# Kernel optimization log

Measured on AMD Instinct MI355X. Metric: run time of the kernel, lower is better.

The kernel has to match this reference:

```python
import math
import jax, jax.numpy as jnp
from jax import lax
import numpy as np


D_MODEL = 2048
BATCH = 2
SEQ = 16384
DEPTH = 1

HEAD_DIM = 128
NSA_HEADS = 8
NSA_KV_GROUPS = 2
NSA_HPG = NSA_HEADS // NSA_KV_GROUPS
CMP_LEN = 32
CMP_STRIDE = 16
SEL_LEN = 64
SEL_TOPK = 16
WINDOW = 512
CMP_HIDDEN = 256
NSA_Q_BLOCK = 64
NSA_WIDTH = NSA_HEADS * HEAD_DIM
DIFF_HEADS = 4
DIFF_V_DIM = 2 * HEAD_DIM
DIFF_Q_BLOCK = 128
DIFF_WIDTH = DIFF_HEADS * DIFF_V_DIM
REL_BUCKETS = 32
REL_MAX_EXACT = 16
REL_MAX_DIST = 128
N_BIAS_HEADS = NSA_HEADS + DIFF_HEADS
D_FF = -(-8 * D_MODEL // (3 * 256)) * 256

EPS = 1e-6
NEG = -1e30
BIG = 1e30

SPLIT_SIZES = (
    NSA_HEADS * HEAD_DIM,
    NSA_KV_GROUPS * HEAD_DIM,
    NSA_KV_GROUPS * HEAD_DIM,
    NSA_KV_GROUPS * HEAD_DIM,
    NSA_KV_GROUPS * HEAD_DIM,
    NSA_KV_GROUPS * HEAD_DIM,
    NSA_KV_GROUPS * HEAD_DIM,
    NSA_HEADS * 3,
    DIFF_HEADS * 2 * HEAD_DIM,
    DIFF_HEADS * 2 * HEAD_DIM,
    DIFF_HEADS * DIFF_V_DIM,
    2 * D_MODEL,
)
D_IN_PROJ = int(sum(SPLIT_SIZES))
SPLIT_POINTS = tuple(int(v) for v in np.cumsum(SPLIT_SIZES)[:-1])


def rms_norm(x, g):
    xf = x.astype(jnp.float32)
    y = xf * lax.rsqrt(jnp.mean(xf * xf, axis=-1, keepdims=True) + EPS)
    return (y * g.astype(jnp.float32)).astype(x.dtype)


def masked_softmax(logits, mask):
    z = jnp.where(mask, logits, NEG)
    m = jnp.max(z, axis=-1, keepdims=True)
    e = jnp.where(mask, jnp.exp(z - m), 0.0)
    return e / jnp.maximum(jnp.sum(e, axis=-1, keepdims=True), 1e-30)


def t5_bucket(rel):
    n = jnp.maximum(rel, 0)
    nf = jnp.maximum(n, 1).astype(jnp.float32)
    large = REL_MAX_EXACT + (jnp.log(nf / REL_MAX_EXACT) / math.log(REL_MAX_DIST / REL_MAX_EXACT)
                             * (REL_BUCKETS - REL_MAX_EXACT)).astype(jnp.int32)
    large = jnp.minimum(large, REL_BUCKETS - 1)
    return jnp.where(n < REL_MAX_EXACT, n, large)


def compress_blocks(kv, pe, w1, w2):
    B, G, S, D = kv.shape
    halves = kv.reshape(B, G, S // CMP_STRIDE, CMP_STRIDE, D)
    nxt = jnp.pad(halves[:, :, 1:], ((0, 0), (0, 0), (0, 1), (0, 0), (0, 0)))
    blocks = jnp.concatenate([halves, nxt], axis=3) + pe
    hid = jax.nn.gelu(blocks.reshape(B, G, S // CMP_STRIDE, CMP_LEN * D) @ w1)
    return hid @ w2


def nsa_mixer(q, k_cmp, v_cmp, k_slc, v_slc, k_win, v_win, gates, table_nsa):
    B, G, P, S, D = q.shape
    scale = D ** -0.5
    n_cmp = S // CMP_STRIDE
    n_sel = S // SEL_LEN
    top_n = min(SEL_TOPK, n_sel)
    r_m = SEL_LEN // CMP_STRIDE
    r_n = CMP_LEN // CMP_STRIDE
    overlap = [sum(1 for m in range(r_m) for n in range(r_n) if m + n == s)
               for s in range(r_m + r_n - 1)]
    k_blk = k_slc.reshape(B, G, n_sel, SEL_LEN, D)
    v_blk = v_slc.reshape(B, G, n_sel, SEL_LEN, D)
    wpad = ((0, 0), (0, 0), (WINDOW, 0), (0, 0))
    k_wp = jnp.pad(k_win, wpad)
    v_wp = jnp.pad(v_win, wpad)
    c_end = jnp.arange(n_cmp, dtype=jnp.int32) * CMP_STRIDE + CMP_LEN - 1
    blk_ids = jnp.arange(n_sel, dtype=jnp.int32)
    sel_off = jnp.arange(SEL_LEN, dtype=jnp.int32)
    bi = jnp.arange(B)[:, None, None, None]
    gi = jnp.arange(G)[None, :, None, None]
    gi5 = gi[..., None]
    span = NSA_Q_BLOCK + WINDOW

    def block(i):
        t0 = i * NSA_Q_BLOCK
        tpos = t0 + jnp.arange(NSA_Q_BLOCK, dtype=jnp.int32)
        qb = lax.dynamic_slice_in_dim(q, t0, NSA_Q_BLOCK, axis=3)
        gb = lax.dynamic_slice_in_dim(gates, t0, NSA_Q_BLOCK, axis=3)
        rel_c = tpos[:, None] - c_end[None, :]
        bias_c = jnp.transpose(table_nsa[t5_bucket(rel_c)], (2, 3, 0, 1)).astype(jnp.float32)
        s_c = jnp.einsum('bgpqd,bgcd->bgpqc', qb, k_cmp).astype(jnp.float32) * scale + bias_c
        p_c = masked_softmax(s_c, rel_c >= 0)
        o_c = jnp.einsum('bgpqc,bgcd->bgpqd', p_c.astype(v_cmp.dtype), v_cmp)
        imp = jnp.pad(p_c.sum(axis=2), ((0, 0), (0, 0), (0, 0), (0, len(overlap) - 1)))
        p_slc = sum(w * imp[..., s: s + n_cmp: r_m] for s, w in enumerate(overlap))
        j_t = (tpos // SEL_LEN)[:, None]
        forced = (blk_ids == 0) | (blk_ids == j_t) | (blk_ids == j_t - 1)
        score = jnp.where(forced, BIG, jnp.where(blk_ids > j_t, NEG, p_slc))
        _, idx = lax.top_k(score, top_n)
        ks = k_blk[bi, gi, idx]
        vs = v_blk[bi, gi, idx]
        spos = idx[..., None] * SEL_LEN + sel_off
        rel_s = tpos[:, None, None] - spos
        bias_s = jnp.moveaxis(table_nsa[t5_bucket(rel_s), gi5], -1, 2).astype(jnp.float32)
        s_s = jnp.einsum('bgpqd,bgqnld->bgpqnl', qb, ks).astype(jnp.float32) * scale + bias_s
        m_sel = top_n * SEL_LEN
        p_s = masked_softmax(s_s.reshape(B, G, P, NSA_Q_BLOCK, m_sel),
                             (rel_s >= 0).reshape(B, G, 1, NSA_Q_BLOCK, m_sel))
        o_s = jnp.einsum('bgpqm,bgqmd->bgpqd', p_s.astype(vs.dtype),
                         vs.reshape(B, G, NSA_Q_BLOCK, m_sel, D))
        kwb = lax.dynamic_slice_in_dim(k_wp, t0, span, axis=2)
        vwb = lax.dynamic_slice_in_dim(v_wp, t0, span, axis=2)
        wpos = t0 - WINDOW + jnp.arange(span, dtype=jnp.int32)
        rel_w = tpos[:, None] - wpos[None, :]
        mask_w = (rel_w >= 0) & (rel_w < WINDOW) & (wpos[None, :] >= 0)
        bias_w = jnp.transpose(table_nsa[t5_bucket(rel_w)], (2, 3, 0, 1)).astype(jnp.float32)
        s_w = jnp.einsum('bgpqd,bgkd->bgpqk', qb, kwb).astype(jnp.float32) * scale + bias_w
        p_w = masked_softmax(s_w, mask_w)
        o_w = jnp.einsum('bgpqk,bgkd->bgpqd', p_w.astype(vwb.dtype), vwb)
        return gb[..., 0:1] * o_c + gb[..., 1:2] * o_s + gb[..., 2:3] * o_w

    out = lax.map(block, jnp.arange(S // NSA_Q_BLOCK, dtype=jnp.int32))
    return out.transpose(1, 0, 4, 2, 3, 5).reshape(B, S, G * P * D)


def diff_mixer(q1, q2, k1, k2, v, lam, table_diff):
    B, H, S, D = q1.shape
    scale = D ** -0.5
    kpos = jnp.arange(S, dtype=jnp.int32)

    def block(i):
        t0 = i * DIFF_Q_BLOCK
        tpos = t0 + jnp.arange(DIFF_Q_BLOCK, dtype=jnp.int32)
        rel = tpos[:, None] - kpos[None, :]
        mask = rel >= 0
        bias = jnp.transpose(table_diff[t5_bucket(rel)], (2, 0, 1)).astype(jnp.float32)
        q1b = lax.dynamic_slice_in_dim(q1, t0, DIFF_Q_BLOCK, axis=2)
        q2b = lax.dynamic_slice_in_dim(q2, t0, DIFF_Q_BLOCK, axis=2)
        a1 = masked_softmax(jnp.einsum('bhqd,bhkd->bhqk', q1b, k1).astype(jnp.float32) * scale + bias, mask)
        a2 = masked_softmax(jnp.einsum('bhqd,bhkd->bhqk', q2b, k2).astype(jnp.float32) * scale + bias, mask)
        a = a1 - lam * a2
        return jnp.einsum('bhqk,bhkd->bhqd', a.astype(v.dtype), v)

    out = lax.map(block, jnp.arange(S // DIFF_Q_BLOCK, dtype=jnp.int32))
    return out.transpose(1, 2, 0, 3, 4).reshape(B, H, S, v.shape[-1])


def setup_inputs(seed: int = 0) -> dict:
    key = jax.random.key(seed)
    ks = jax.random.split(key, 24)

    def nrm(k, shape, scale):
        return jax.random.normal(k, shape, jnp.float32) * scale

    kvin = CMP_LEN * HEAD_DIM
    return {
        'x': nrm(ks[0], (BATCH, SEQ, D_MODEL), 1.0),
        'norm_mix_g': 1.0 + nrm(ks[1], (DEPTH, D_MODEL), 0.02),
        'w_in': nrm(ks[2], (DEPTH, D_MODEL, D_IN_PROJ), D_MODEL ** -0.5),
        'cmp_pe_k': nrm(ks[3], (DEPTH, CMP_LEN, HEAD_DIM), 0.1),
        'cmp_pe_v': nrm(ks[4], (DEPTH, CMP_LEN, HEAD_DIM), 0.1),
        'cmp_w1_k': nrm(ks[5], (DEPTH, kvin, CMP_HIDDEN), kvin ** -0.5),
        'cmp_w2_k': nrm(ks[6], (DEPTH, CMP_HIDDEN, HEAD_DIM), CMP_HIDDEN ** -0.5),
        'cmp_w1_v': nrm(ks[7], (DEPTH, kvin, CMP_HIDDEN), kvin ** -0.5),
        'cmp_w2_v': nrm(ks[8], (DEPTH, CMP_HIDDEN, HEAD_DIM), CMP_HIDDEN ** -0.5),
        'diff_lq1': nrm(ks[9], (DEPTH, HEAD_DIM), 0.1),
        'diff_lk1': nrm(ks[10], (DEPTH, HEAD_DIM), 0.1),
        'diff_lq2': nrm(ks[11], (DEPTH, HEAD_DIM), 0.1),
        'diff_lk2': nrm(ks[12], (DEPTH, HEAD_DIM), 0.1),
        'diff_head_g': 1.0 + nrm(ks[13], (DEPTH, DIFF_HEADS, DIFF_V_DIM), 0.02),
        'w_up_nsa': nrm(ks[14], (DEPTH, NSA_WIDTH, D_MODEL), NSA_WIDTH ** -0.5),
        'w_up_diff': nrm(ks[15], (DEPTH, DIFF_WIDTH, D_MODEL), DIFF_WIDTH ** -0.5),
        'w_out': nrm(ks[16], (DEPTH, D_MODEL, D_MODEL), D_MODEL ** -0.5),
        'norm_ff_g': 1.0 + nrm(ks[17], (DEPTH, D_MODEL), 0.02),
        'w_ff_in': nrm(ks[18], (DEPTH, D_MODEL, 2 * D_FF), D_MODEL ** -0.5),
        'w_ff_out': nrm(ks[19], (DEPTH, D_FF, D_MODEL), D_FF ** -0.5),
        'rel_bias_table': nrm(ks[20], (REL_BUCKETS, N_BIAS_HEADS), 0.1),
        'norm_final_g': 1.0 + nrm(ks[21], (D_MODEL,), 0.02),
    }


def reference(x, norm_mix_g, w_in, cmp_pe_k, cmp_pe_v, cmp_w1_k, cmp_w2_k, cmp_w1_v, cmp_w2_v,
              diff_lq1, diff_lk1, diff_lq2, diff_lk2, diff_head_g, w_up_nsa, w_up_diff, w_out,
              norm_ff_g, w_ff_in, w_ff_out, rel_bias_table, norm_final_g):
    B, S, _ = x.shape
    G, P, HD = NSA_KV_GROUPS, NSA_HPG, HEAD_DIM
    table_nsa = rel_bias_table[:, :NSA_HEADS].reshape(REL_BUCKETS, G, P)
    table_diff = rel_bias_table[:, NSA_HEADS:]

    def groups(t, n):
        return t.reshape(B, S, n, -1).transpose(0, 2, 1, 3)

    for l in range(DEPTH):
        h = rms_norm(x, norm_mix_g[l])
        proj = h @ w_in[l]
        (q_n, kc, vc, ksl, vsl, kw, vw, g_n, q_d, k_d, v_d, g_m) = jnp.split(proj, SPLIT_POINTS, axis=-1)
        q_n = q_n.reshape(B, S, G, P, HD).transpose(0, 2, 3, 1, 4)
        k_cmp = compress_blocks(groups(kc, G), cmp_pe_k[l], cmp_w1_k[l], cmp_w2_k[l])
        v_cmp = compress_blocks(groups(vc, G), cmp_pe_v[l], cmp_w1_v[l], cmp_w2_v[l])
        nsa_gates = jax.nn.sigmoid(g_n.reshape(B, S, G, P, 3).transpose(0, 2, 3, 1, 4))
        o_nsa = nsa_mixer(q_n, k_cmp, v_cmp, groups(ksl, G), groups(vsl, G),
                          groups(kw, G), groups(vw, G), nsa_gates, table_nsa)
        q_d = q_d.reshape(B, S, DIFF_HEADS, 2, HD)
        k_d = k_d.reshape(B, S, DIFF_HEADS, 2, HD)
        q1 = q_d[:, :, :, 0].transpose(0, 2, 1, 3)
        q2 = q_d[:, :, :, 1].transpose(0, 2, 1, 3)
# ... rest of the reference not shown
```

## Files before the change

kernel.hip:

```cpp
#include <hip/hip_runtime.h>
#include <hip/hip_cooperative_groups.h>
#include <cstdio>
#include <cstdint>
namespace cg = cooperative_groups;

#ifndef MK_N_LAUNCHES
#define MK_N_LAUNCHES 1
#endif
#define CMP_IN_P4 1
#define DUP_MASK 0x0

#define LAS __attribute__((address_space(3)))
typedef unsigned short bf16_t;
typedef short bf16x8 __attribute__((ext_vector_type(8)));
typedef short s16x4 __attribute__((ext_vector_type(4)));
typedef float f32x4 __attribute__((ext_vector_type(4)));
typedef float f32x16 __attribute__((ext_vector_type(16)));
typedef unsigned u32x4 __attribute__((ext_vector_type(4)));
typedef unsigned u32x2 __attribute__((ext_vector_type(2)));

constexpr int SEQ = 16384, NBATCH = 2, TOK = NBATCH * SEQ, DM = 2048, DFF = 5632, HD = 128;
constexpr int NPROJ_SRC = 9752, NPROJ = 9984;
constexpr int KCROWS = SEQ + 16;
constexpr float SM_SCALE = 0.08838834764831845f;
// ... 306 lines not shown
};
}

namespace att {
constexpr int D = 128, NW = 8, QBLK = 32, KVBLK = 64, QB = NW * QBLK;
constexpr int SHM_V = KVBLK * D * 2, SHM_K = KVBLK * D * 2;
constexpr int LDS_TB = 2 * SHM_V + 2 * SHM_K + NW * 64 * 4;
constexpr int LDS_TBX = LDS_TB + 12 * 128 * 4;
constexpr int TBXN = 544, TBX0 = 320;
constexpr int LDS_SEL = LDS_TBX + 12 * TBXN * 4;
constexpr int LDS_PSLC = LDS_TB + 12 * 128 * 4;
constexpr int BAND = 113;
constexpr float THR = 8.f;
#define KSWZ(row, colB) ((row) * 256 + ((colB) ^ (((row) & 7) << 4)))
#define SBAR() __builtin_amdgcn_sched_barrier(0)
__device__ __forceinline__ int v_st(int k, int c) { const int kk = (k & ~0xC) | ((k & 4) << 1) | ((k & 8) >> 1); return ((kk >> 3) * 4 + (c >> 5)) * 512 + ((kk & 7) * 32 + (c & 31)) * 2; }
__device__ __forceinline__ int v_rd_base(int lane) { return ((lane & 3) << 3) | (((lane >> 2) & 3) << 6) | (((lane >> 4) & 1) << 5) | (((lane >> 5) & 1) << 8); }
constexpr int v_rd_off(int d0, int ks, int half) { return d0 * 512 + ks * 4096 + half * 2048; }
__device__ __forceinline__ int crow(int r, int hi) { return (r & 3) + 8 * (r >> 2) + 4 * hi; }
__device__ __forceinline__ bf16x8 load8(const bf16_t* p) { return *reinterpret_cast<const bf16x8*>(p); }

__device__ __forceinline__ void bias_mask_tile(f32x16& p0, f32x16& p1, int dq, unsigned W, const float* tbx) {
    const float NEG = -__builtin_inff();
    const float* bp = tbx + (dq - 63);
#pragma unroll
    for (int r = 0; r < 16; ++r) {
        const int c = (r & 3) + 8 * (r >> 2);
        const unsigned r0 = (unsigned)(dq - c), r1 = (unsigned)(dq - c - 32);
        const float b0 = bp[63 - c], b1 = bp[31 - c];
        p0[r] = r0 >= W ? NEG : p0[r] + b0;
        p1[r] = r1 >= W ? NEG : p1[r] + b1;
        if ((r & 3) == 3) __builtin_amdgcn_sched_barrier(0);
    }
}
__device__ __forceinline__ void mask_tile(f32x16& p0, f32x16& p1, int dq, unsigned W) {
    const float NEG = -__builtin_inff();
#pragma unroll
    for (int r = 0; r < 16; ++r) {
        const int c = (r & 3) + 8 * (r >> 2);
        if ((unsigned)(dq - c) >= W) p0[r] = NEG;
        if ((unsigned)(dq - c - 32) >= W) p1[r] = NEG;
    }
}
__device__ __forceinline__ void partialSM(f32x16& p0, f32x16& p1, float& m_reg, float& mn, float& alpha) {
    float pmax = p0[0];
#pragma unroll
    for (int r = 1; r < 16; ++r) pmax = fmaxf(pmax, p0[r]);
#pragma unroll
    for (int r = 0; r < 16; ++r) pmax = fmaxf(pmax, p1[r]);
    { auto rr = __builtin_amdgcn_permlane32_swap(__float_as_uint(pmax), __float_as_uint(pmax), false, false);
      pmax = fmaxf(__uint_as_float(rr[0]), __uint_as_float(rr[1])); }
    constexpr float C2 = 1.4426950408889634f * SM_SCALE;
    if (__builtin_expect(__all((pmax - m_reg) * SM_SCALE <= THR), 1)) { mn = m_reg; alpha = 1.f; }
    else { mn = fmaxf(m_reg, pmax); alpha = __builtin_amdgcn_exp2f((m_reg - mn) * C2); m_reg = mn; }
    const float mnL = -mn * C2;
#pragma unroll
    for (int r = 0; r < 16; ++r) p0[r] = fmaf(p0[r], C2, mnL);
#pragma unroll
    for (int r = 0; r < 16; ++r) p1[r] = fmaf(p1[r], C2, mnL);
#pragma unroll
    for (int r = 0; r < 16; ++r) p0[r] = __builtin_amdgcn_exp2f(p0[r]);
}
#define PK4(P, B_, OUT) do { unsigned a0 = cvtpk(P[B_+0], P[B_+1]), a1 = cvtpk(P[B_+2], P[B_+3]);                          \
        unsigned b0 = cvtpk(P[B_+4], P[B_+5]), b1 = cvtpk(P[B_+6], P[B_+7]);                                             \
        auto r0 = __builtin_amdgcn_permlane32_swap(a0, b0, false, false); auto r1 = __builtin_amdgcn_permlane32_swap(a1, b1, false, false); \
        u32x4 w = {r0[0], r1[0], r0[1], r1[1]}; OUT = *reinterpret_cast<bf16x8*>(&w); } while (0)
__device__ __forceinline__ void finishSM(f32x16& p0, f32x16& p1, float alpha, float& l_reg, bf16x8& pa0, bf16x8& pa1, bf16x8& pa2, bf16x8& pa3) {
#pragma unroll
    for (int r = 0; r < 16; ++r) p1[r] = __builtin_amdgcn_exp2f(p1[r]);
    float ps = 0;
#pragma unroll
    for (int r = 0; r < 16; ++r) ps += p0[r];
#pragma unroll
    for (int r = 0; r < 16; ++r) ps += p1[r];
    { auto rr = __builtin_amdgcn_permlane32_swap(__float_as_uint(ps), __float_as_uint(ps), false, false);
      ps = __uint_as_float(rr[0]) + __uint_as_float(rr[1]); }
    l_reg = l_reg * alpha + ps;
    PK4(p0, 0, pa0); PK4(p0, 8, pa1); PK4(p1, 0, pa2); PK4(p1, 8, pa3);
}
template <int KB, bool SK>
__device__ __forceinline__ void qkt(f32x16& p0, f32x16& p1, const char* K_lds, int r32, int hi, const bf16x8* qr, bool act) {
    if (SK && !act) return;
    p0 = f32x16{}; p1 = f32x16{};
    __builtin_amdgcn_s_setprio(1);
    const char* kb[4];
#pragma unroll
    for (int dd = 0; dd < 4; ++dd) kb[dd] = K_lds + KB * SHM_K + KSWZ(r32, (dd * 16 + hi * 8) * 2);
#pragma unroll
    for (int d0 = 0; d0 < 8; ++d0) { const char* a = kb[d0 & 3] + (d0 >> 2) * 128;
        bf16x8 b0 = *reinterpret_cast<const bf16x8*>(a);
        bf16x8 b1 = *reinterpret_cast<const bf16x8*>(a + 32 * 256);
        p0 = __builtin_amdgcn_mfma_f32_32x32x16_bf16(b0, qr[d0], p0, 0, 0, 0);
        p1 = __builtin_amdgcn_mfma_f32_32x32x16_bf16(b1, qr[d0], p1, 0, 0, 0); }
    __builtin_amdgcn_s_setprio(0);
}
template <int VB, bool SK>
__device__ __forceinline__ void pv_tile(f32x16* o, int vb0, bf16x8 pa0, bf16x8 pa1, bf16x8 pa2, bf16x8 pa3, bool act) {
    if (SK && !act) return;
#define TRRD(dst, off) asm volatile("ds_read_b64_tr_b16 %0, %1 offset:%2" : "=&v"(dst) : "v"(vb0), "i"(off) : "memory")
#define PV_D0(d0) do { s16x4 l0, l1, l2, l3, h0, h1, h2, h3; constexpr int b_ = VB * SHM_V + v_rd_off(d0, 0, 0); \
        TRRD(l0, b_); TRRD(h0, b_ + 2048); TRRD(l1, b_ + 4096); TRRD(h1, b_ + 6144); TRRD(l2, b_ + 8192); TRRD(h2, b_ + 10240); TRRD(l3, b_ + 12288); TRRD(h3, b_ + 14336); \
        asm volatile("s_waitcnt lgkmcnt(0)" ::: "memory"); SBAR();   \
        o[d0] = __builtin_amdgcn_mfma_f32_32x32x16_bf16(pa0, (bf16x8){l0[0], l0[1], l0[2], l0[3], h0[0], h0[1], h0[2], h0[3]}, o[d0], 0, 0, 0);   \
        o[d0] = __builtin_amdgcn_mfma_f32_32x32x16_bf16(pa1, (bf16x8){l1[0], l1[1], l1[2], l1[3], h1[0], h1[1], h1[2], h1[3]}, o[d0], 0, 0, 0);   \
        o[d0] = __builtin_amdgcn_mfma_f32_32x32x16_bf16(pa2, (bf16x8){l2[0], l2[1], l2[2], l2[3], h2[0], h2[1], h2[2], h2[3]}, o[d0], 0, 0, 0);   \
        o[d0] = __builtin_amdgcn_mfma_f32_32x32x16_bf16(pa3, (bf16x8){l3[0], l3[1], l3[2], l3[3], h3[0], h3[1], h3[2], h3[3]}, o[d0], 0, 0, 0); } while (0)
    __builtin_amdgcn_s_setprio(1); PV_D0(0); PV_D0(1); PV_D0(2); PV_D0(3); __builtin_amdgcn_s_setprio(0);
#undef PV_D0
#undef TRRD
}

__device__ __forceinline__ void pv_tile2(f32x16* o, f32x16* o2, int vb0, bf16x8 pa0, bf16x8 pa1, bf16x8 pa2, bf16x8 pa3) {
#define TRRD(dst, off) asm volatile("ds_read_b64_tr_b16 %0, %1 offset:%2" : "=&v"(dst) : "v"(vb0), "i"(off) : "memory")
#define PV2_D0(d0) do { s16x4 l0, l1, l2, l3, h0, h1, h2, h3, L0, L1, L2, L3, H0, H1, H2, H3; constexpr int b_ = v_rd_off(d0, 0, 0), c_ = SHM_V + v_rd_off(d0, 0, 0); \
        TRRD(l0, b_); TRRD(h0, b_ + 2048); TRRD(L0, c_); TRRD(H0, c_ + 2048); TRRD(l1, b_ + 4096); TRRD(h1, b_ + 6144); TRRD(L1, c_ + 4096); TRRD(H1, c_ + 6144); \
        TRRD(l2, b_ + 8192); TRRD(h2, b_ + 10240); TRRD(L2, c_ + 8192); TRRD(H2, c_ + 10240); TRRD(l3, b_ + 12288); TRRD(h3, b_ + 14336); TRRD(L3, c_ + 12288); TRRD(H3, c_ + 14336); \
        asm volatile("s_waitcnt lgkmcnt(0)" ::: "memory"); SBAR();   \
        o[d0]  = __builtin_amdgcn_mfma_f32_32x32x16_bf16(pa0, (bf16x8){l0[0], l0[1], l0[2], l0[3], h0[0], h0[1], h0[2], h0[3]}, o[d0], 0, 0, 0);   \
        o2[d0] = __builtin_amdgcn_mfma_f32_32x32x16_bf16(pa0, (bf16x8){L0[0], L0[1], L0[2], L0[3], H0[0], H0[1], H0[2], H0[3]}, o2[d0], 0, 0, 0);  \
        o[d0]  = __builtin_amdgcn_mfma_f32_32x32x16_bf16(pa1, (bf16x8){l1[0], l1[1], l1[2], l1[3], h1[0], h1[1], h1[2], h1[3]}, o[d0], 0, 0, 0);   \
        o2[d0] = __builtin_amdgcn_mfma_f32_32x32x16_bf16(pa1, (bf16x8){L1[0], L1[1], L1[2], L1[3], H1[0], H1[1], H1[2], H1[3]}, o2[d0], 0, 0, 0);  \
        o[d0]  = __builtin_amdgcn_mfma_f32_32x32x16_bf16(pa2, (bf16x8){l2[0], l2[1], l2[2], l2[3], h2[0], h2[1], h2[2], h2[3]}, o[d0], 0, 0, 0);   \
        o2[d0] = __builtin_amdgcn_mfma_f32_32x32x16_bf16(pa2, (bf16x8){L2[0], L2[1], L2[2], L2[3], H2[0], H2[1], H2[2], H2[3]}, o2[d0], 0, 0, 0);  \
        o[d0]  = __builtin_amdgcn_mfma_f32_32x32x16_bf16(pa3, (bf16x8){l3[0], l3[1], l3[2], l3[3], h3[0], h3[1], h3[2], h3[3]}, o[d0], 0, 0, 0);   \
        o2[d0] = __builtin_amdgcn_mfma_f32_32x32x16_bf16(pa3, (bf16x8){L3[0], L3[1], L3[2], L3[3], H3[0], H3[1], H3[2], H3[3]}, o2[d0], 0, 0, 0); } while (0)
    __builtin_amdgcn_s_setprio(1); PV2_D0(0); PV2_D0(1); PV2_D0(2); PV2_D0(3); __builtin_amdgcn_s_setprio(0);
#undef PV2_D0
#undef TRRD
}

struct BlockRef { const bf16_t* Q; const bf16_t* K; const bf16_t* V; bf16_t* O; int P0; const float* tb; const unsigned* sel; const bf16_t* V2; bf16_t* O2; };
struct Seam { bf16x8 qr[8]; bf16x8 st_v0, st_v1, st_k0, st_k1; };
__device__ __forceinline__ int swa_jlo(int P0, int W) { const int lowk = P0 - W + 1; return lowk > 0 ? lowk / KVBLK : 0; }
#define ROW(p, k0, rr) ((const bf16_t*)((const char*)((p) + (size_t)((k0) + ((rr) - sr)) * D) + loff))
#define VMW() asm volatile("s_waitcnt vmcnt(0)" ::: "memory")
#define VMWN(n) asm volatile("s_waitcnt vmcnt(%0)" :: "i"(n) : "memory")
#define SLOAD_H(Kp, Vp, k0) do { S.st_v0 = load8(ROW(Vp, k0, sr)); S.st_v1 = load8(ROW(Vp, k0, 32 + sr));              \
                         S.st_k0 = load8(ROW(Kp, k0, sr)); S.st_k1 = load8(ROW(Kp, k0, 32 + sr)); } while (0)
#define SWRITE_HK(bf) do { *(bf16x8*)(K_lds + (bf) * SHM_K + kws) = S.st_k0; *(bf16x8*)(K_lds + (bf) * SHM_K + kws + 32 * 256) = S.st_k1; } while (0)
#define SWRITE_HV(bf) do { *(bf16x8*)(V_lds + (bf) * SHM_V + vst0) = S.st_v0; *(bf16x8*)(V_lds + (bf) * SHM_V + vst1) = S.st_v1; } while (0)
#define SWRITE_H(bf) do { SWRITE_HV(bf); SWRITE_HK(bf); } while (0)
template <int MODE> __device__ __forceinline__ int mode_w() { return MODE == 1 ? 512 : (1 << 30); }
template <int MODE> __device__ __forceinline__ size_t qrow_off(int wid, int r) { return MODE == 2 ? ((size_t)(r >> 3) * SEQ + wid * 8 + (r & 7)) * D : (size_t)(wid * QBLK + r) * D; }
__device__ __forceinline__ void sel_stage(const BlockRef& b, char* lds, int par, int wid) {
    const int tid = wid * 64 + lane_id();
    if (tid < 128) { const u32x4 w = *(const u32x4*)(b.sel + (size_t)(b.P0 + (tid >> 1)) * 8 + (tid & 1) * 4);
        *(u32x4*)(lds + LDS_SEL + par * 2048 + (tid >> 1) * 32 + (tid & 1) * 16) = w; }
}
template <int MODE>
__device__ __forceinline__ void attn_prime(const BlockRef& cur, char* lds, Seam& S, int par, const int wid) {
    const int W = mode_w<MODE>();
    const int lane = lane_id(), tid = wid * 64 + lane, r32 = lane & 31, hi = lane >> 5;
    const int sr = tid >> 4, sc = (tid & 15) * 8, kws = KSWZ(sr, sc * 2); char* K_lds = lds + 2 * SHM_V;
    const unsigned loff = (unsigned)(sr * D + sc) * 2u;
    const int kb0 = swa_jlo(cur.P0, W) * KVBLK;
#pragma unroll
    for (int d0 = 0; d0 < 8; ++d0) S.qr[d0] = load8(cur.Q + qrow_off<MODE>(wid, r32) + d0 * 16 + hi * 8);
    if (MODE == 2) sel_stage(cur, lds, par, wid);
    SLOAD_H(cur.K, cur.V, kb0); VMW(); SWRITE_HK(0);
    __syncthreads();
}
template <int MODE>
__device__ __forceinline__ void attn_block(const BlockRef& cur, const BlockRef& nxt, char* lds, Seam& S, int par, const int wid) {
    constexpr bool SK = MODE == 2;
    const int W = mode_w<MODE>();
    const int lane = lane_id(), tid = wid * 64 + lane, r32 = lane & 31, hi = lane >> 5;
    const int j_lo = swa_jlo(cur.P0, W);
    constexpr int WROWS = MODE == 2 ? 8 : QBLK, BROWS = MODE == 2 ? 64 : QB;
    const int j_hi = (cur.P0 + BROWS - 1) / KVBLK + 1;
    const int NT = j_hi - j_lo;
    const int kbn = swa_jlo(nxt.P0, W) * KVBLK;
    const int qlo = cur.P0 + wid * WROWS, qm = qlo + (MODE == 2 ? (r32 & 7) : r32) - 4 * hi;
    char* V_lds = lds; char* K_lds = lds + 2 * SHM_V;
    float* ws = (float*)(lds + 2 * SHM_V + 2 * SHM_K) + wid * 64; float* li_l = ws, * al_l = ws + 32;
    const float* tb = cur.tb + (MODE == 2 ? (r32 >> 3) * TBXN : 0);
    const unsigned* selrow = (const unsigned*)(lds + LDS_SEL + par * 2048) + (wid * 8 + (r32 & 7)) * 8;
    unsigned selw = 0u;
    float m_reg = -1e30f, l_reg = 0; f32x16 o[4] = {};
    const int sr = tid >> 4, sc = (tid & 15) * 8, vst0 = v_st(sr, sc), vst1 = v_st(32 + sr, sc), kws = KSWZ(sr, sc * 2);
    const unsigned loff = (unsigned)(sr * D + sc) * 2u;
    const int vb0 = (int)(uintptr_t)V_lds + v_rd_base(lane);
    const bf16_t* Kh = cur.K; const bf16_t* Vh = cur.V;
#define RESC(a) do { if (__any((a) < 1.f)) { if (hi == 0) al_l[r32] = (a); asm volatile("s_waitcnt lgkmcnt(0)" ::: "memory");              \
                     for (int d_ = 0; d_ < 4; ++d_) for (int r = 0; r < 16; ++r) o[d_][r] *= al_l[crow(r, hi)]; } } while (0)
#define KBASE(t) ((j_lo + (t)) * KVBLK)
#define GEOACT(t) (KBASE(t) <= qlo + WROWS - 1 && KBASE(t) + KVBLK - 1 >= qlo - W + 1)
#define SETACT(actX, bitX, t) do { if (MODE == 2) { const int j_ = j_lo + (t); if ((j_ & 31) == 0 || (t) == 0) selw = selrow[j_ >> 5]; \
                                   actX = GEOACT(t) && __any(((selw >> (j_ & 31)) & 1u) != 0u); } else { actX = GEOACT(t); } } while (0)
#define MASKT(P0_, P1_, actX, bitX, t) do { const int kb_ = KBASE(t); if (!SK || actX) {                                             \
        if (kb_ + KVBLK - 1 + BAND > qlo) bias_mask_tile(P0_, P1_, qm - kb_, (unsigned)W, tb);                                        \
        else if (MODE == 1 && kb_ <= qlo + WROWS - 1 - W) mask_tile(P0_, P1_, qm - kb_, (unsigned)W);                                  \
        if (MODE == 2) { if (((selw >> ((j_lo + (t)) & 31)) & 1u) == 0u) { const float NEG_ = -__builtin_inff(); _Pragma("unroll") for (int r_ = 0; r_ < 16; ++r_) { P0_[r_] = NEG_; P1_[r_] = NEG_; } } } } } while (0)
    constexpr int NQL = 8;
#define SEAM_K0() do { VMWN(NQL); SWRITE_HK(0); SBAR(); } while (0)
    f32x16 pA0, pA1, pB0, pB1; float mnA, mnB, alA, alB; bf16x8 pa0, pa1, pa2, pa3;
    bool actA = true, actB = true; unsigned bitA = 1u, bitB = 1u;
    SWRITE_HV(0); SBAR();
    if (NT > 1) { SLOAD_H(Kh, Vh, KBASE(1)); }
    SETACT(actA, bitA, 0);
    SBAR(); qkt<0, SK>(pA0, pA1, K_lds, r32, hi, S.qr, actA);
    if (!SK || actA) { MASKT(pA0, pA1, actA, bitA, 0); partialSM(pA0, pA1, m_reg, mnA, alA); } else alA = 1.f;
    if (NT > 1) { VMW(); SWRITE_H(1); }
    __syncthreads();
#define HALF_STEP(PX0, PX1, mnX, alX, actX, bitX, PY0, PY1, alY, actY, t, KB, VB, SB) do {                                    \
        SETACT(actX, bitX, t);                                                                                                \
        SBAR(); qkt<KB, SK>(PX0, PX1, K_lds, r32, hi, S.qr, actX);                                                            \
        if (!SK || actY) finishSM(PY0, PY1, alY, l_reg, pa0, pa1, pa2, pa3); SBAR();                                          \
        if ((t) + 1 < NT) { SLOAD_H(Kh, Vh, KBASE((t) + 1)); SBAR(); }                                                        \
        pv_tile<VB, SK>(o, vb0, pa0, pa1, pa2, pa3, actY);                                                                    \
// ... 477 lines not shown
        }
        for (int m = gw; m < TOK; m += NGW) rms_row<true>(x + (size_t)m * DM, args.in[I_NMG], XN + (size_t)m * DM, lane);
        for (int o = gw; o < 512; o += NGW) {
            const int kv = o >> 8, n = o & 255; const float* pe = args.in[kv ? I_PEV : I_PEK]; const float* w1 = args.in[kv ? I_W1V : I_W1K];
            float s = 0.f; for (int k = lane; k < 4096; k += 64) s += pe[k] * w1[(size_t)k * 256 + n];
            s = wave_sum(s); if (lane == 0) ((float*)(ws + (kv ? WS_BV : WS_BK)))[n] = s;
        }
        if (bx == 0 && tid < 32) ((unsigned*)ws)[tid] = 0u;
        { const int gt = bx * 512 + tid;
          if (gt < 2048) { const int slab = gt >> 8, off = (gt & 255) * 8; bf16_t* p = (bf16_t*)(ws + (slab < 4 ? WS_KC : WS_VC)) + ((size_t)(slab & 3) * KCROWS + SEQ) * 128 + off;
              *(u32x4*)p = (u32x4){0u, 0u, 0u, 0u}; } }
    }
    SEAM(0);
#ifdef EXTRA_SYNCS
    for (int es = 0; es < EXTRA_SYNCS; ++es) cg::this_grid().sync();
#endif
    REPS(1) if (IN(1)) {
        if (rep_) cg::this_grid().sync();
        pg8::Gemm g{XN, (const bf16_t*)(ws + WS_WIN), TOK, NPROJ, DM, DM, TOK / 256, 0};
        pg8::StaticOrder S; S.init(TOK, NPROJ, G, bx);
        pg8::EpiProj E{ws};
        pg8::gemm_phase(ldsl, g, S, E, wave);
    }
    SEAM(1);
    REPS(2) if (IN(2) && !CMP_IN_P4) {
        if (rep_) cg::this_grid().sync();
        for (int kv = 0; kv < 2; ++kv) {
            pg8::Gemm g{(const bf16_t*)(ws + (kv ? WS_VC : WS_KC)), (const bf16_t*)(ws + (kv ? WS_W1V : WS_W1K)), 4096, 256, 4096, 2048, 4, (size_t)KCROWS * 128};
            pg8::StaticOrder S; S.init(4096, 256, G, (bx + 128 * kv) % G);
            pg8::EpiCmp1 E{(bf16_t*)(ws + (kv ? WS_HV : WS_HK)), (const float*)(ws + (kv ? WS_BV : WS_BK))};
            pg8::gemm_phase(ldsl, g, S, E, wave);
        }
    }
    if (!CMP_IN_P4) SEAM(2);
    REPS(3) if (IN(3) && !CMP_IN_P4) {
        if (rep_) cg::this_grid().sync();
        for (int kv = 0; kv < 2; ++kv) {
            pg8::Gemm g{(const bf16_t*)(ws + (kv ? WS_HV : WS_HK)), (const bf16_t*)(ws + (kv ? WS_W2V : WS_W2K)), 4096, 256, 256, 256, 16, 0};
            pg8::StaticOrder S; S.init(4096, 256, G, (bx + 128 * kv) % G);
            pg8::EpiCmp2 E{(bf16_t*)(ws + (kv ? WS_VCMP : WS_KCMP))};
            pg8::gemm_phase(ldsl, g, S, E, wave);
        }
    }
    if (!CMP_IN_P4) SEAM(3);
    REPS(4) if (IN(4)) {
        if (rep_) cg::this_grid().sync();
        if (CMP_IN_P4) {
            for (int u = bx; u < 32; u += G) {
                const int kv = u >> 4, pm = u & 15;
                {
                    const bf16_t* A = (const bf16_t*)(ws + (kv ? WS_VC : WS_KC)) + (size_t)(pm >> 2) * KCROWS * 128 + (size_t)(pm & 3) * 256 * 2048;
                    pg8::Gemm g{A, (const bf16_t*)(ws + (kv ? WS_W1V : WS_W1K)), 256, 256, 4096, 2048, 1, 0};
                    pg8::StaticOrder S; S.init(256, 256, 1, 0);
                    pg8::EpiCmp1 E{(bf16_t*)(ws + (kv ? WS_HV : WS_HK)) + (size_t)pm * 256 * 256, (const float*)(ws + (kv ? WS_BV : WS_BK))};
                    pg8::gemm_phase(ldsl, g, S, E, wave);
                }
                __builtin_amdgcn_fence(__ATOMIC_RELEASE, "agent"); asm volatile("s_waitcnt vmcnt(0)" ::: "memory"); __syncthreads(); __builtin_amdgcn_fence(__ATOMIC_ACQUIRE, "agent");
                {
                    pg8::Gemm g{(const bf16_t*)(ws + (kv ? WS_HV : WS_HK)) + (size_t)pm * 256 * 256, (const bf16_t*)(ws + (kv ? WS_W2V : WS_W2K)), 256, 256, 256, 256, 1, 0};
                    pg8::StaticOrder S; S.init(256, 256, 1, 0);
                    pg8::EpiCmp2 E{(bf16_t*)(ws + (kv ? WS_VCMP : WS_KCMP)) + (size_t)pm * 256 * 128};
                    pg8::gemm_phase(ldsl, g, S, E, wave);
                }
            }
            __syncthreads();
        }
        load_bias_tables((char*)lds, args.in[I_TAB], wave * 64 + lane_id(), att::A3_TBX);
        const bf16_t* QD = (const bf16_t*)(ws + WS_QD); const bf16_t* KD = (const bf16_t*)(ws + WS_KD); const bf16_t* VD = (const bf16_t*)(ws + WS_VD);
        bf16_t* O12 = (bf16_t*)(ws + WS_O12);
        const int total = 16 * 32 * 2;
        auto ref = [&](int idx) { const int L = idx >> 1, pass = idx & 1, vq = (G == 256) ? (L >> 8) * 8 + (L & 7) : (L >> 5), xx = (G == 256) ? ((L >> 3) & 31) : (L & 31), qb = pass ? 63 - xx : xx;
            const int bh = vq >> 1;
            att::BlockRef r; r.Q = QD + ((size_t)vq * SEQ + (size_t)qb * 256) * 128; r.K = KD + (size_t)vq * SEQ * 128;
            r.V = VD + (size_t)(bh * 2) * SEQ * 128; r.V2 = VD + (size_t)(bh * 2 + 1) * SEQ * 128;
            r.O = O12 + ((size_t)(vq * 2) * SEQ + (size_t)qb * 256) * 128; r.O2 = O12 + ((size_t)(vq * 2 + 1) * SEQ + (size_t)qb * 256) * 128; r.P0 = qb * 256;
            r.tb = (const float*)(lds + att::A3_TBX) + (8 + (bh & 3)) * att::TBXN + att::TBX0; r.sel = nullptr; return r; };
        (void)total;
        auto refq = [&](int vq, int qb) { const int bh = vq >> 1;
            att::BlockRef r; r.Q = QD + ((size_t)vq * SEQ + (size_t)qb * 256) * 128; r.K = KD + (size_t)vq * SEQ * 128;
            r.V = VD + (size_t)(bh * 2) * SEQ * 128; r.V2 = VD + (size_t)(bh * 2 + 1) * SEQ * 128;
            r.O = O12 + ((size_t)(vq * 2) * SEQ + (size_t)qb * 256) * 128; r.O2 = O12 + ((size_t)(vq * 2 + 1) * SEQ + (size_t)qb * 256) * 128; r.P0 = qb * 256;
            r.tb = (const float*)(lds + att::A3_TBX) + (8 + (bh & 3)) * att::TBXN + att::TBX0; r.sel = nullptr; return r; };
        unsigned* qctr = (unsigned*)ws; volatile unsigned* qw = (volatile unsigned*)(lds + LDS_BYTES - 16);
        for (int rnd = 0; rnd < 2; ++rnd) {
            const int vq = rnd * 8 + (bx & 7);
            for (;;) {
                __syncthreads();
                if (tid == 0) *qw = atomicAdd(qctr + vq, 1u);
                __syncthreads();
                const unsigned w = (unsigned)__builtin_amdgcn_readfirstlane((int)*qw);
                if (w >= 64u) break;
                att::attn_block3(refq(vq, 63 - (int)w), (char*)lds, wave);
            }
        }
    }
    asm volatile("" ::: "memory");
    REPS(15) if (IN(4)) {
        if (rep_) cg::this_grid().sync();
        __syncthreads();
        load_bias_tables((char*)lds, args.in[I_TAB], wave * 64 + lane_id(), att::A2_TBX);
        const bf16_t* QN = (const bf16_t*)(ws + WS_QN);
#ifndef NO_WIN
        {
            const bf16_t* KW = (const bf16_t*)(ws + WS_KW); const bf16_t* VW = (const bf16_t*)(ws + WS_VW); bf16_t* OW = (bf16_t*)((char*)out + OW_OFF);
            const int total = 16 * 64;
            auto ref = [&](int L) { const int bh = L >> 6, qb = L & 63, kvh = (bh >> 3) * 2 + ((bh & 7) >> 2);
                att::BlockRef r; r.Q = QN + ((size_t)bh * SEQ + (size_t)qb * 256) * 128; r.K = KW + (size_t)kvh * SEQ * 128; r.V = VW + (size_t)kvh * SEQ * 128;
                r.O = OW + ((size_t)bh * SEQ + (size_t)qb * 256) * 128; r.P0 = qb * 256; r.tb = (const float*)(lds + att::A2_TBX) + (bh & 7) * att::TBXN + att::TBX0; r.sel = nullptr; r.V2 = nullptr; r.O2 = nullptr; return r; };
            {
                unsigned* qctr = (unsigned*)ws + 24; volatile unsigned* qw = (volatile unsigned*)(lds + LDS_BYTES - 16);
                for (;;) {
                    __syncthreads();
                    if (tid == 0) *qw = atomicAdd(qctr, 1u);
                    __syncthreads();
                    const unsigned w = (unsigned)__builtin_amdgcn_readfirstlane((int)*qw);
                    if (w >= (unsigned)total) break;
                    att::attn_block2<1, false>(ref((int)w), (char*)lds, wave);
                }
            }
        }
#endif
    }
    SEAM(4);
    REPS(5) if (IN(5)) {
        if (rep_) cg::this_grid().sync();
        load_bias_tables((char*)lds, args.in[I_TAB], wave * 64 + lane_id());
        {
            unsigned* qctr = (unsigned*)ws + 20; volatile unsigned* qw = (volatile unsigned*)(lds + LDS_BYTES - 16); const int bg = bx & 3;
            for (;;) {
                __syncthreads();
                if (tid == 0) *qw = atomicAdd(qctr + bg, 1u);
                __syncthreads();
                const unsigned w = (unsigned)__builtin_amdgcn_readfirstlane((int)*qw);
                if (w >= 256u) break;
                att::cmp_item((char*)lds, ws, (float*)((char*)out + OC_OFF), bg >> 1, bg & 1, 255 - (int)w, wave);
            }
        }
    }
    SEAM(5);
    REPS(6) if (IN(6)) {
        if (rep_) cg::this_grid().sync();
        load_bias_tables((char*)lds, args.in[I_TAB], wave * 64 + lane_id());
        const bf16_t* QN = (const bf16_t*)(ws + WS_QN);
        __syncthreads();
#ifndef NO_SEL
        {
            const bf16_t* KS = (const bf16_t*)(ws + WS_KSL); const bf16_t* VS = (const bf16_t*)(ws + WS_VSL); bf16_t* OS = (bf16_t*)((char*)out + OS_OFF);
            const unsigned* SELM = (const unsigned*)(ws + WS_SELM);
            const int total = 4 * 128 * 2;
            auto ref = [&](int idx) { const int L = idx >> 1, pass = idx & 1, bg = (G == 256) ? (L & 3) : (L >> 7), xx = (G == 256) ? ((((L >> 2) & 1) * 2 + (L >> 8)) * 32 + ((L >> 3) & 31)) : (L & 127), qb = pass ? 255 - xx : xx;
                const size_t qo = ((size_t)((bg >> 1) * 8 + (bg & 1) * 4) * SEQ + (size_t)qb * 64) * 128;
                att::BlockRef r; r.Q = QN + qo; r.K = KS + (size_t)bg * SEQ * 128; r.V = VS + (size_t)bg * SEQ * 128;
                r.O = OS + qo; r.P0 = qb * 64; r.tb = (const float*)(lds + att::LDS_TBX) + ((bg & 1) * 4) * att::TBXN + att::TBX0;
                r.sel = SELM + (size_t)bg * SEQ * 8; r.V2 = nullptr; r.O2 = nullptr; return r; };
            (void)total;
            unsigned* qctr = (unsigned*)ws + 16; volatile unsigned* qw = (volatile unsigned*)(lds + LDS_BYTES - 16); const int bgq = bx & 3;
            auto refs = [&](int qb) { const int bg = bgq; const size_t qo = ((size_t)((bg >> 1) * 8 + (bg & 1) * 4) * SEQ + (size_t)qb * 64) * 128;
                att::BlockRef r; r.Q = QN + qo; r.K = KS + (size_t)bg * SEQ * 128; r.V = VS + (size_t)bg * SEQ * 128;
                r.O = OS + qo; r.P0 = qb * 64; r.tb = (const float*)(lds + att::LDS_TBX) + ((bg & 1) * 4) * att::TBXN + att::TBX0;
                r.sel = SELM + (size_t)bg * SEQ * 8; r.V2 = nullptr; r.O2 = nullptr; return r; };
#define SEL_FETCH(dst) do { __syncthreads(); if (tid == 0) *qw = atomicAdd(qctr + bgq, 1u); __syncthreads(); dst = (unsigned)__builtin_amdgcn_readfirstlane((int)*qw); } while (0)
            unsigned w0; SEL_FETCH(w0);
            if (w0 < 256u) {
                att::BlockRef cur = refs(255 - (int)w0); att::Seam S; int par = 0;
                att::attn_prime<2>(cur, (char*)lds, S, par, wave);
                for (;;) {
                    unsigned wn; SEL_FETCH(wn);
                    const bool last = wn >= 256u;
                    const att::BlockRef nxt = last ? cur : refs(255 - (int)wn);
                    att::attn_block<2>(cur, nxt, (char*)lds, S, par, wave);
                    if (last) break;
                    cur = nxt; par ^= 1;
                }
            }
#undef SEL_FETCH
        }
#endif
    }
    SEAM(6);
    REPS(7) if (IN(7)) {
        if (rep_) cg::this_grid().sync();
        float lam;
        { const float* q1 = args.in[I_LQ1]; const float* k1 = args.in[I_LK1]; const float* q2 = args.in[I_LQ2]; const float* k2 = args.in[I_LK2];
          float s1 = q1[lane] * k1[lane] + q1[lane + 64] * k1[lane + 64], s2 = q2[lane] * k2[lane] + q2[lane + 64] * k2[lane + 64];
          s1 = wave_sum(s1); s2 = wave_sum(s2); lam = expf(s1) - expf(s2) + 0.2f; }
        const bf16_t* OC = (const bf16_t*)((char*)out + OC_OFF); const bf16_t* OS = (const bf16_t*)((char*)out + OS_OFF); const bf16_t* OW = (const bf16_t*)((char*)out + OW_OFF);
        const bf16_t* O12 = (const bf16_t*)(ws + WS_O12); const float* GN = (const float*)(ws + WS_GN); const float* hg = args.in[I_HG];
        bf16_t* ONSA = (bf16_t*)(ws + WS_ONSA); bf16_t* OD = (bf16_t*)(ws + WS_OD);
        for (int m = gw; m < TOK; m += NGW) {
            const int b = m >> 14, s = m & (SEQ - 1);
            {
                const int h = lane >> 3, d = (lane & 7) * 16; const size_t off = ((size_t)(b * 8 + h) * SEQ + s) * 128 + d;
                const float g0 = GN[(size_t)m * 24 + h * 3], g1 = GN[(size_t)m * 24 + h * 3 + 1], g2 = GN[(size_t)m * 24 + h * 3 + 2];
#pragma unroll
                for (int e = 0; e < 2; ++e) { f32x4 c0, c1, s0, s1, w0, w1;
                    pg8::unpack8(*(const u32x4*)(OC + off + e * 8), c0, c1); pg8::unpack8(*(const u32x4*)(OS + off + e * 8), s0, s1); pg8::unpack8(*(const u32x4*)(OW + off + e * 8), w0, w1);
                    *(u32x4*)(ONSA + (size_t)m * 1024 + h * 128 + d + e * 8) = pg8::pack8v(c0 * g0 + s0 * g1 + w0 * g2, c1 * g0 + s1 * g1 + w1 * g2); }
            }
            {
                const int h = lane >> 4, j = (lane & 15) * 16, vhalf = j >> 7, d = j & 127;
                const size_t o1 = ((size_t)(((b * 4 + h) * 2 + 0) * 2 + vhalf) * SEQ + s) * 128 + d, o2 = ((size_t)(((b * 4 + h) * 2 + 1) * 2 + vhalf) * SEQ + s) * 128 + d;
                f32x4 v[4]; float ss = 0.f;
#pragma unroll
                for (int e = 0; e < 2; ++e) { f32x4 a0, a1, b0, b1; pg8::unpack8(*(const u32x4*)(O12 + o1 + e * 8), a0, a1); pg8::unpack8(*(const u32x4*)(O12 + o2 + e * 8), b0, b1);
                    v[2 * e] = a0 - b0 * lam; v[2 * e + 1] = a1 - b1 * lam; }
#pragma unroll
                for (int e = 0; e < 4; ++e) ss += (v[e].x * v[e].x + v[e].y * v[e].y) + (v[e].z * v[e].z + v[e].w * v[e].w);
                ss = row16_sum(ss);
                const float rstd = rsqrtf(ss * (1.f / 256.f) + RMS_EPS) * 0.8f;
                const f32x4* gp = (const f32x4*)(hg + h * 256 + j);
#pragma unroll
                for (int e = 0; e < 2; ++e) *(u32x4*)(OD + (size_t)m * 1024 + h * 256 + j + e * 8) = pg8::pack8v(v[2 * e] * rstd * gp[2 * e], v[2 * e + 1] * rstd * gp[2 * e + 1]);
            }
        }
    }
    SEAM(7);
    REPS(8) if (IN(8)) {
        if (rep_) cg::this_grid().sync();
#ifdef PROBE8
        { pg8::Gemm g{(const bf16_t*)(ws + WS_ONSA), (const bf16_t*)(ws + WS_WUPN), TOK, DM, 1024, 1024, TOK / 256, 0};
          pg8::StaticOrder S; S.init(TOK, DM, G, bx); pg8::EpiUp<0> E{(bf16_t*)(ws + WS_QN), (const bf16_t*)(ws + WS_GM)}; pg8::gemm_phase(ldsl, g, S, E, wave); }
        { pg8::Gemm g{(const bf16_t*)(ws + WS_OD), (const bf16_t*)(ws + WS_WUPD), TOK, DM, 1024, 1024, TOK / 256, 0};
          pg8::StaticOrder S; S.init(TOK, DM, G, bx); pg8::EpiUp<1> E{(bf16_t*)(ws + WS_QN), (const bf16_t*)(ws + WS_GM)}; pg8::gemm_phase(ldsl, g, S, E, wave); }
        cg::this_grid().sync();
#endif
        pg8::Gemm g{(const bf16_t*)(ws + WS_ONSA), (const bf16_t*)(ws + WS_WUPN), TOK, DM, 1024, 1024, TOK / 256, 0};
        pg8::StaticOrder S; S.init(TOK, DM, G, bx);
        pg8::EpiUp<0> E{(bf16_t*)(ws + WS_MIX), (const bf16_t*)(ws + WS_GM)};
        pg8::gemm_phase(ldsl, g, S, E, wave);
    }
    if (IN(9)) {
        pg8::Gemm g{(const bf16_t*)(ws + WS_OD), (const bf16_t*)(ws + WS_WUPD), TOK, DM, 1024, 1024, TOK / 256, 0};
        pg8::StaticOrder S; S.init(TOK, DM, G, bx);
        pg8::EpiUp<1> E{(bf16_t*)(ws + WS_MIX), (const bf16_t*)(ws + WS_GM)};
        pg8::gemm_phase(ldsl, g, S, E, wave);
    }
    SEAM(9);
    REPS(10) if (IN(10)) {
        if (rep_) cg::this_grid().sync();
        pg8::Gemm g{(const bf16_t*)(ws + WS_MIX), (const bf16_t*)(ws + WS_WOUT), TOK, DM, DM, DM, TOK / 256, 0};
        pg8::StaticOrder S; S.init(TOK, DM, G, bx);
        pg8::EpiRes E{x, out};
        pg8::gemm_phase(ldsl, g, S, E, wave);
    }
    SEAM(10);
    REPS(11) if (IN(11)) { if (rep_) cg::this_grid().sync(); for (int m = gw; m < TOK; m += NGW) rms_row<true>(out + (size_t)m * DM, args.in[I_NFG], XN + (size_t)m * DM, lane); }
    SEAM(11);
    REPS(12) if (IN(12)) {
        if (rep_) cg::this_grid().sync();
        pg8::Gemm g{XN, (const bf16_t*)(ws + WS_WFFI), TOK, 2 * DFF, DM, DM, TOK / 256, 0};
        pg8::StaticOrder S; S.init(TOK, 2 * DFF, G, bx);
        pg8::EpiSwiglu E{(bf16_t*)(ws + WS_HID)};
// ... 50 lines not shown
```

Measured before the change: 7.463 ms.

## Add work stealing across queues and drop MFMA priority hints

The compression, selection and diff-attention stages now let each block move on to other groups' atomic work queues once its own queue is empty, instead of exiting. This evens out load imbalance at the tail of each stage. The s_setprio raises around the QK^T and PV MFMA sequences are also removed, which changes how the hardware arbitrates between waves. Stealing adds extra atomic fetches and block-wide syncs per queue switch. It also reduces K/V locality, because a block may jump between different head groups.

```diff
diff --git a/kernel.hip b/kernel.hip
--- a/kernel.hip
+++ b/kernel.hip
@@ -412,7 +412,6 @@
 __device__ __forceinline__ void qkt(f32x16& p0, f32x16& p1, const char* K_lds, int r32, int hi, const bf16x8* qr, bool act) {
     if (SK && !act) return;
     p0 = f32x16{}; p1 = f32x16{};
-    __builtin_amdgcn_s_setprio(1);
     const char* kb[4];
 #pragma unroll
     for (int dd = 0; dd < 4; ++dd) kb[dd] = K_lds + KB * SHM_K + KSWZ(r32, (dd * 16 + hi * 8) * 2);
@@ -422,7 +421,6 @@
         bf16x8 b1 = *reinterpret_cast<const bf16x8*>(a + 32 * 256);
         p0 = __builtin_amdgcn_mfma_f32_32x32x16_bf16(b0, qr[d0], p0, 0, 0, 0);
         p1 = __builtin_amdgcn_mfma_f32_32x32x16_bf16(b1, qr[d0], p1, 0, 0, 0); }
-    __builtin_amdgcn_s_setprio(0);
 }
 template <int VB, bool SK>
 __device__ __forceinline__ void pv_tile(f32x16* o, int vb0, bf16x8 pa0, bf16x8 pa1, bf16x8 pa2, bf16x8 pa3, bool act) {
@@ -435,7 +433,7 @@
         o[d0] = __builtin_amdgcn_mfma_f32_32x32x16_bf16(pa1, (bf16x8){l1[0], l1[1], l1[2], l1[3], h1[0], h1[1], h1[2], h1[3]}, o[d0], 0, 0, 0);   \
         o[d0] = __builtin_amdgcn_mfma_f32_32x32x16_bf16(pa2, (bf16x8){l2[0], l2[1], l2[2], l2[3], h2[0], h2[1], h2[2], h2[3]}, o[d0], 0, 0, 0);   \
         o[d0] = __builtin_amdgcn_mfma_f32_32x32x16_bf16(pa3, (bf16x8){l3[0], l3[1], l3[2], l3[3], h3[0], h3[1], h3[2], h3[3]}, o[d0], 0, 0, 0); } while (0)
-    __builtin_amdgcn_s_setprio(1); PV_D0(0); PV_D0(1); PV_D0(2); PV_D0(3); __builtin_amdgcn_s_setprio(0);
+    PV_D0(0); PV_D0(1); PV_D0(2); PV_D0(3);
 #undef PV_D0
 #undef TRRD
 }
@@ -454,7 +452,7 @@
         o2[d0] = __builtin_amdgcn_mfma_f32_32x32x16_bf16(pa2, (bf16x8){L2[0], L2[1], L2[2], L2[3], H2[0], H2[1], H2[2], H2[3]}, o2[d0], 0, 0, 0);  \
         o[d0]  = __builtin_amdgcn_mfma_f32_32x32x16_bf16(pa3, (bf16x8){l3[0], l3[1], l3[2], l3[3], h3[0], h3[1], h3[2], h3[3]}, o[d0], 0, 0, 0);   \
         o2[d0] = __builtin_amdgcn_mfma_f32_32x32x16_bf16(pa3, (bf16x8){L3[0], L3[1], L3[2], L3[3], H3[0], H3[1], H3[2], H3[3]}, o2[d0], 0, 0, 0); } while (0)
-    __builtin_amdgcn_s_setprio(1); PV2_D0(0); PV2_D0(1); PV2_D0(2); PV2_D0(3); __builtin_amdgcn_s_setprio(0);
+    PV2_D0(0); PV2_D0(1); PV2_D0(2); PV2_D0(3);
 #undef PV2_D0
 #undef TRRD
 }
@@ -1098,8 +1096,8 @@
             r.O = O12 + ((size_t)(vq * 2) * SEQ + (size_t)qb * 256) * 128; r.O2 = O12 + ((size_t)(vq * 2 + 1) * SEQ + (size_t)qb * 256) * 128; r.P0 = qb * 256;
             r.tb = (const float*)(lds + att::A3_TBX) + (8 + (bh & 3)) * att::TBXN + att::TBX0; r.sel = nullptr; return r; };
         unsigned* qctr = (unsigned*)ws; volatile unsigned* qw = (volatile unsigned*)(lds + LDS_BYTES - 16);
-        for (int rnd = 0; rnd < 2; ++rnd) {
-            const int vq = rnd * 8 + (bx & 7);
+        for (int qi = 0; qi < 16; ++qi) {
+            const int vq = qi == 0 ? (bx & 7) : (qi == 1 ? 8 + (bx & 7) : ((qi & 1) ? 0 : 8) + (((bx & 7) + (qi >> 1)) & 7));
             for (;;) {
                 __syncthreads();
                 if (tid == 0) *qw = atomicAdd(qctr + vq, 1u);
@@ -1142,14 +1140,17 @@
         if (rep_) cg::this_grid().sync();
         load_bias_tables((char*)lds, args.in[I_TAB], wave * 64 + lane_id());
         {
-            unsigned* qctr = (unsigned*)ws + 20; volatile unsigned* qw = (volatile unsigned*)(lds + LDS_BYTES - 16); const int bg = bx & 3;
-            for (;;) {
-                __syncthreads();
-                if (tid == 0) *qw = atomicAdd(qctr + bg, 1u);
-                __syncthreads();
-                const unsigned w = (unsigned)__builtin_amdgcn_readfirstlane((int)*qw);
-                if (w >= 256u) break;
-                att::cmp_item((char*)lds, ws, (float*)((char*)out + OC_OFF), bg >> 1, bg & 1, 255 - (int)w, wave);
+            unsigned* qctr = (unsigned*)ws + 20; volatile unsigned* qw = (volatile unsigned*)(lds + LDS_BYTES - 16);
+            for (int qi = 0; qi < 4; ++qi) {
+                const int bg = ((bx & 3) + qi) & 3;
+                for (;;) {
+                    __syncthreads();
+                    if (tid == 0) *qw = atomicAdd(qctr + bg, 1u);
+                    __syncthreads();
+                    const unsigned w = (unsigned)__builtin_amdgcn_readfirstlane((int)*qw);
+                    if (w >= 256u) break;
+                    att::cmp_item((char*)lds, ws, (float*)((char*)out + OC_OFF), bg >> 1, bg & 1, 255 - (int)w, wave);
+                }
             }
         }
     }
@@ -1171,19 +1172,21 @@
                 r.sel = SELM + (size_t)bg * SEQ * 8; r.V2 = nullptr; r.O2 = nullptr; return r; };
             (void)total;
             unsigned* qctr = (unsigned*)ws + 16; volatile unsigned* qw = (volatile unsigned*)(lds + LDS_BYTES - 16); const int bgq = bx & 3;
-            auto refs = [&](int qb) { const int bg = bgq; const size_t qo = ((size_t)((bg >> 1) * 8 + (bg & 1) * 4) * SEQ + (size_t)qb * 64) * 128;
+            auto refs = [&](int code) { const int bg = code >> 8, qb = code & 255; const size_t qo = ((size_t)((bg >> 1) * 8 + (bg & 1) * 4) * SEQ + (size_t)qb * 64) * 128;
                 att::BlockRef r; r.Q = QN + qo; r.K = KS + (size_t)bg * SEQ * 128; r.V = VS + (size_t)bg * SEQ * 128;
                 r.O = OS + qo; r.P0 = qb * 64; r.tb = (const float*)(lds + att::LDS_TBX) + ((bg & 1) * 4) * att::TBXN + att::TBX0;
                 r.sel = SELM + (size_t)bg * SEQ * 8; r.V2 = nullptr; r.O2 = nullptr; return r; };
-#define SEL_FETCH(dst) do { __syncthreads(); if (tid == 0) *qw = atomicAdd(qctr + bgq, 1u); __syncthreads(); dst = (unsigned)__builtin_amdgcn_readfirstlane((int)*qw); } while (0)
-            unsigned w0; SEL_FETCH(w0);
-            if (w0 < 256u) {
-                att::BlockRef cur = refs(255 - (int)w0); att::Seam S; int par = 0;
+            int sqi = 0;
+#define SEL_FETCH(dst) do { dst = -1; while (sqi < 4) { const int bg_ = (bgq + sqi) & 3; __syncthreads(); if (tid == 0) *qw = atomicAdd(qctr + bg_, 1u); __syncthreads(); \
+                const unsigned w_ = (unsigned)__builtin_amdgcn_readfirstlane((int)*qw); if (w_ < 256u) { dst = (bg_ << 8) | (255 - (int)w_); break; } ++sqi; } } while (0)
+            int w0; SEL_FETCH(w0);
+            if (w0 >= 0) {
+                att::BlockRef cur = refs(w0); att::Seam S; int par = 0;
                 att::attn_prime<2>(cur, (char*)lds, S, par, wave);
                 for (;;) {
-                    unsigned wn; SEL_FETCH(wn);
-                    const bool last = wn >= 256u;
-                    const att::BlockRef nxt = last ? cur : refs(255 - (int)wn);
+                    int wn; SEL_FETCH(wn);
+                    const bool last = wn < 0;
+                    const att::BlockRef nxt = last ? cur : refs(wn);
                     att::attn_block<2>(cur, nxt, (char*)lds, S, par, wave);
                     if (last) break;
                     cur = nxt; par ^= 1;
```

Measured after the change: 7.462 ms (median of 2 runs). Within noise of the previous version (-0.0%).
